# Kernel tuning notes

Measured on AMD Instinct MI355X. Metric: run time of the kernel, lower is better.

The kernel has to match this reference:

```python
"""Hybrid streaming-encoder trunk: 4 interleaved layers (A, B, A, B).

Layer i uses token mixer (i mod 2) alone, followed by a dense squared-ReLU MLP.
  A: chunked band attention. Each frame attends to its own 64-frame chunk and the
     8 previous chunks, computed per chunk against a gathered 576-key band, with a
     per-layer learned bias indexed by clipped relative distance per head.
  B: differential attention (Diff-Transformer). Two softmax maps per head, weights
     softmax1 - lambda * softmax2, per-head RMSNorm, scaled by (1 - lambda_init).
     Block-causal chunk mask, T5 bucketed relative bias (table shared by all B
     layers) added to both maps' logits; swept in 128-query blocks.
Sandwich RMSNorm around every sub-layer; the post-norm output is added to the residual.

Inputs:  x (BATCH, SEQ, D_MODEL) float32 plus parameters (see setup_inputs).
Output:  (BATCH, SEQ, D_MODEL).
"""
import math
import jax
import jax.numpy as jnp
from jax import lax

D_MODEL = 2048
BATCH = 1
SEQ = 16384
DEPTH = 4

CHUNK = 64
N_MIXERS = 2
N_A = (DEPTH + N_MIXERS - 1) // N_MIXERS
N_B = DEPTH // N_MIXERS

A_HEADS = 16
A_HEAD_DIM = D_MODEL // A_HEADS
A_LEFT_CHUNKS = 8
A_PAD = A_LEFT_CHUNKS * CHUNK
A_BAND = (A_LEFT_CHUNKS + 1) * CHUNK
A_REL_CLIP = 128

B_HEADS = 8
B_QK_DIM = D_MODEL // (2 * B_HEADS)
B_V_DIM = 2 * B_QK_DIM
Q_BLOCK = 128

T5_BUCKETS = 32
T5_MAX_DIST = 128

D_FF = 4 * D_MODEL

EPS = 1e-6
NEG_INF = -1e30


def rmsnorm(x, g):
    xf = x.astype(jnp.float32)
    y = xf * lax.rsqrt(jnp.mean(xf * xf, axis=-1, keepdims=True) + EPS)
    return (y * g.astype(jnp.float32)).astype(x.dtype)


def lambda_init_fn(layer):
    return 0.8 - 0.6 * math.exp(-0.3 * layer)


def t5_bucket(rel):
    """Bidirectional T5 bucket of rel = key_pos - query_pos (int32)."""
    half = T5_BUCKETS // 2
    max_exact = half // 2
    ret = (rel > 0).astype(jnp.int32) * half
    n = jnp.abs(rel)
    nf = jnp.maximum(n, 1).astype(jnp.float32)
    large = max_exact + (jnp.log(nf / max_exact) / math.log(T5_MAX_DIST / max_exact)
                         * (half - max_exact)).astype(jnp.int32)
    large = jnp.minimum(large, half - 1)
    return ret + jnp.where(n < max_exact, n, large)


def chunk_band_attention(h, w_qkv, w_o, rel_bias):
    b, s, _ = h.shape
    q, k, v = jnp.split(h @ w_qkv, 3, axis=-1)
    q = q.reshape(b, s, A_HEADS, A_HEAD_DIM)
    k = jnp.pad(k.reshape(b, s, A_HEADS, A_HEAD_DIM), ((0, 0), (A_PAD, 0), (0, 0), (0, 0)))
    v = jnp.pad(v.reshape(b, s, A_HEADS, A_HEAD_DIM), ((0, 0), (A_PAD, 0), (0, 0), (0, 0)))
    rel = (jnp.arange(A_BAND) - A_PAD)[None, :] - jnp.arange(CHUNK)[:, None]
    idx = jnp.clip(rel, -A_REL_CLIP, A_REL_CLIP) + A_REL_CLIP
    bias = jnp.transpose(rel_bias[idx], (2, 0, 1)).astype(jnp.float32)
    scale = A_HEAD_DIM ** -0.5
    band_offs = jnp.arange(A_BAND) - A_PAD

    def one_chunk(c):
        start = c * CHUNK
        qc = lax.dynamic_slice_in_dim(q, start, CHUNK, axis=1)
        kc = lax.dynamic_slice_in_dim(k, start, A_BAND, axis=1)
        vc = lax.dynamic_slice_in_dim(v, start, A_BAND, axis=1)
        logits = jnp.einsum('bqhd,bkhd->bhqk', qc, kc).astype(jnp.float32) * scale + bias
        valid = (start + band_offs) >= 0
        logits = jnp.where(valid[None, None, None, :], logits, NEG_INF)
        p = jax.nn.softmax(logits, axis=-1).astype(vc.dtype)
        return jnp.einsum('bhqk,bkhd->bqhd', p, vc)

    o = lax.map(one_chunk, jnp.arange(s // CHUNK))
    o = jnp.moveaxis(o, 0, 1).reshape(b, s, D_MODEL)
    return o @ w_o


def diff_attention(h, w_qkv, w_o, lam, subln_g, t5_table, lambda_init):
    b, s, _ = h.shape
    q, k, v = jnp.split(h @ w_qkv, 3, axis=-1)
    q = q.reshape(b, s, B_HEADS, 2, B_QK_DIM)
    k = k.reshape(b, s, B_HEADS, 2, B_QK_DIM)
    v = v.reshape(b, s, B_HEADS, B_V_DIM)
    lf = lam.astype(jnp.float32)
    lam_full = jnp.exp(jnp.sum(lf[0] * lf[1])) - jnp.exp(jnp.sum(lf[2] * lf[3])) + lambda_init
    scale = B_QK_DIM ** -0.5
    k_pos = jnp.arange(s)
    k_chunk = k_pos // CHUNK

    def one_block(blk):
        start = blk * Q_BLOCK
        qb = lax.dynamic_slice_in_dim(q, start, Q_BLOCK, axis=1)
        logits = jnp.einsum('bqhmd,bkhmd->bmhqk', qb, k).astype(jnp.float32) * scale
        q_pos = start + jnp.arange(Q_BLOCK)
        rel = k_pos[None, :] - q_pos[:, None]
        bias = jnp.transpose(t5_table[t5_bucket(rel)], (2, 0, 1)).astype(jnp.float32)
        allowed = k_chunk[None, :] <= (q_pos // CHUNK)[:, None]
        logits = jnp.where(allowed, logits + bias, NEG_INF)
        p = jax.nn.softmax(logits, axis=-1)
        attn = p[:, 0] - lam_full * p[:, 1]
        return jnp.einsum('bhqk,bkhe->bqhe', attn.astype(v.dtype), v)

    o = lax.map(one_block, jnp.arange(s // Q_BLOCK))
    o = jnp.moveaxis(o, 0, 1).reshape(b, s, B_HEADS, B_V_DIM)
    o = rmsnorm(o, subln_g) * (1.0 - lambda_init)
    return o.reshape(b, s, D_MODEL) @ w_o


def squared_relu_mlp(h, w_up, w_down):
    return jnp.square(jax.nn.relu(h @ w_up)) @ w_down


def setup_inputs(seed: int = 0) -> dict:
    key = jax.random.key(seed)
    ks = jax.random.split(key, 12)
    f32 = jnp.float32
    x = jax.random.normal(ks[0], (BATCH, SEQ, D_MODEL), f32)
    norm_g = 1.0 + 0.05 * jax.random.normal(ks[1], (DEPTH, 4, D_MODEL), f32)
    a_w_qkv = jax.random.normal(ks[2], (N_A, D_MODEL, 3 * D_MODEL), f32) * D_MODEL ** -0.5
    a_w_o = jax.random.normal(ks[3], (N_A, D_MODEL, D_MODEL), f32) * D_MODEL ** -0.5
    a_rel_bias = 0.5 * jax.random.normal(ks[4], (N_A, 2 * A_REL_CLIP + 1, A_HEADS), f32)
    b_w_qkv = jax.random.normal(ks[5], (N_B, D_MODEL, 3 * D_MODEL), f32) * D_MODEL ** -0.5
    b_w_o = jax.random.normal(ks[6], (N_B, D_MODEL, D_MODEL), f32) * D_MODEL ** -0.5
    b_lambda = 0.1 * jax.random.normal(ks[7], (N_B, 4, B_QK_DIM), f32)
    b_subln_g = 1.0 + 0.05 * jax.random.normal(ks[8], (N_B, B_V_DIM), f32)
    t5_bias = 0.5 * jax.random.normal(ks[9], (T5_BUCKETS, B_HEADS), f32)
    w_up = jax.random.normal(ks[10], (DEPTH, D_MODEL, D_FF), f32) * D_MODEL ** -0.5
    w_down = jax.random.normal(ks[11], (DEPTH, D_FF, D_MODEL), f32) * D_FF ** -0.5
    return {"x": x, "norm_g": norm_g, "a_w_qkv": a_w_qkv, "a_w_o": a_w_o,
            "a_rel_bias": a_rel_bias, "b_w_qkv": b_w_qkv, "b_w_o": b_w_o,
            "b_lambda": b_lambda, "b_subln_g": b_subln_g, "t5_bias": t5_bias,
            "w_up": w_up, "w_down": w_down}


def reference(x, norm_g, a_w_qkv, a_w_o, a_rel_bias, b_w_qkv, b_w_o, b_lambda,
              b_subln_g, t5_bias, w_up, w_down):
    h = x
    for layer in range(DEPTH):
        g = norm_g[layer]
        i = layer // N_MIXERS
        y = rmsnorm(h, g[0])
        if layer % N_MIXERS == 0:
            y = chunk_band_attention(y, a_w_qkv[i], a_w_o[i], a_rel_bias[i])
        else:
            y = diff_attention(y, b_w_qkv[i], b_w_o[i], b_lambda[i], b_subln_g[i],
                               t5_bias, lambda_init_fn(layer))
        h = h + rmsnorm(y, g[1])
        y = rmsnorm(h, g[2])
        h = h + rmsnorm(squared_relu_mlp(y, w_up[layer], w_down[layer]), g[3])
    return h
```

## Files before the change

kernel.hip:

```cpp
#include <hip/hip_runtime.h>
#include <hip/hip_cooperative_groups.h>
#include <cstdio>
#include <cstdint>
#include <cmath>
namespace cg = cooperative_groups;
#ifndef MK_ONE_LAUNCH
#define MK_ONE_LAUNCH 1
#endif
namespace pg8 {
#define PG8_LAS __attribute__((address_space(3)))
typedef unsigned short bf16_t;
typedef short bf16x8 __attribute__((ext_vector_type(8)));
typedef float f32x4 __attribute__((ext_vector_type(4)));
typedef unsigned u32x4 __attribute__((ext_vector_type(4)));
constexpr int BM = 256, BK = 64, HALF = 128, HTB = HALF * BK * 2  , STAGE_BYTES = 8 * HTB, NXCD = 8, WGM = 8;

__host__ __device__ __forceinline__ int lds_byte(int r, int c) { const int st = (r >> 4) * 2 + (c >> 5), rr = r & 15, cc = c & 31, ob = rr * 64 + cc * 2; return st * 1024 + (ob ^ (((ob >> 9) & 1) << 5)); }
__host__ __device__ __forceinline__ void stage_rc(int b, int& R, int& C) { const int st = b / 1024, sb = b % 1024, swz = sb ^ (((sb >> 9) & 1) << 5); R = (st >> 1) * 16 + swz / 64; C = (st & 1) * 32 + (swz % 64) / 2; }
__host__ __device__ __forceinline__ int perm32(int rho) { const int n = rho >> 4, i = rho & 15; return 8 * (i >> 2) + 4 * n + (i & 3); }

struct Unit { int pm, pn; };
struct Gemm { const bf16_t* A; const bf16_t* Bt; int M, N, K; };

struct StaticOrder {
// ... 99 lines not shown
            if (last && has_next) S.a_ready(nxt);
            if constexpr (SP2) {
            PG8_LDB(B0, 0, 0); PG8_LDB(B1, 0, 1); PG8_SCHED; PG8_LDA(At, 0, 0); PG8_STAGE(PG8_SA(1, 0), a1, voffA); PG8_STAGE(PG8_SA(1, 1), a1 + hstep, voffA);
            PG8_WAIT_V(8); PG8_WAIT_L(0); PG8_BAR; PG8_MMA(0, 0, At, B0); PG8_MMA(0, 1, At, B1); PG8_BAR; PG8_SCHED;
            PG8_LDA(At, 0, 1); PG8_STAGE(PG8_SB(0, 0), b2, voffB); PG8_STAGE(PG8_SB(0, 1), b2 + hstep, voffB);
            PG8_WAIT_V(6); PG8_WAIT_L(0); PG8_BAR; PG8_MMA(1, 0, At, B0); PG8_MMA(1, 1, At, B1); PG8_BAR; PG8_SCHED;
            PG8_LDB(B0, 1, 0); PG8_LDB(B1, 1, 1); PG8_SCHED; PG8_LDA(At, 1, 0); PG8_STAGE(PG8_SA(0, 0), a2, voffA); PG8_STAGE(PG8_SA(0, 1), a2 + hstep, voffA);
            PG8_WAIT_V(8); PG8_WAIT_L(0); PG8_BAR; PG8_MMA(0, 0, At, B0); PG8_MMA(0, 1, At, B1); PG8_BAR; PG8_SCHED;
            PG8_LDA(At, 1, 1); PG8_STAGE(PG8_SB(1, 0), b3, voffB); PG8_STAGE(PG8_SB(1, 1), b3 + hstep, voffB); (void)a3;
            PG8_WAIT_V(6); PG8_WAIT_L(0); PG8_BAR; PG8_MMA(1, 0, At, B0); PG8_MMA(1, 1, At, B1); PG8_BAR; PG8_SCHED;
            } else {
            PG8_LDB(B0, 0, 0); PG8_SCHED; PG8_LDA(At, 0, 0); PG8_STAGE(PG8_SA(1, 1), a1 + hstep, voffA);
            PG8_WAIT_L(8); PG8_BAR; PG8_WAIT_L(0); PG8_MMA(0, 0, At, B0); PG8_BAR; PG8_SCHED;
            PG8_LDB(B1, 0, 1); PG8_STAGE(PG8_SB(0, 0), b2, voffB);
            PG8_BAR; PG8_WAIT_L(0); PG8_MMA(0, 1, At, B1); PG8_BAR;
            PG8_LDA(At, 0, 1); PG8_STAGE(PG8_SA(0, 0), a2, voffA);
            PG8_BAR; PG8_WAIT_L(0); PG8_MMA(1, 0, At, B0); PG8_BAR; PG8_SCHED;
            PG8_STAGE(PG8_SB(0, 1), b2 + hstep, voffB);
            PG8_WAIT_V(6); PG8_BAR; PG8_MMA(1, 1, At, B1); PG8_BAR;
            PG8_LDB(B0, 1, 0); PG8_SCHED; PG8_LDA(At, 1, 0); PG8_STAGE(PG8_SA(0, 1), a2 + hstep, voffA);
            PG8_WAIT_L(8); PG8_BAR; PG8_WAIT_L(0); PG8_MMA(0, 0, At, B0); PG8_BAR; PG8_SCHED;
            PG8_LDB(B1, 1, 1); PG8_STAGE(PG8_SB(1, 0), b3, voffB);
            PG8_BAR; PG8_WAIT_L(0); PG8_MMA(0, 1, At, B1); PG8_BAR;
            PG8_LDA(At, 1, 1); PG8_STAGE(PG8_SA(1, 0), a3, voffA);
            PG8_BAR; PG8_WAIT_L(0); PG8_MMA(1, 0, At, B0); PG8_BAR; PG8_SCHED;
            PG8_STAGE(PG8_SB(1, 1), b3 + hstep, voffB);
            PG8_WAIT_V(6); PG8_BAR; PG8_MMA(1, 1, At, B1); PG8_BAR;
            }
        }
        if constexpr (ALIGN_EPI) { if (wr == 0) PG8_BAR; }
        if constexpr (!Epi::AFTER_DRAIN) { E(acc, cur, wr, wc, fr, fq); S.done(cur); }
        if (!has_next) break;
#pragma unroll
        for (int a = 0; a < 2; ++a)
#pragma unroll
            for (int b = 0; b < 2; ++b)
#pragma unroll
                for (int m = 0; m < 4; ++m)
#pragma unroll
                    for (int n = 0; n < 2; ++n) acc[a][b][m][n] = (f32x4){0.f, 0.f, 0.f, 0.f};
        cur = nxt; cA = nA; cB = nB; ++ui;
        if constexpr (ALIGN_EPI) { if (wr == 1) PG8_BAR; }
    }
    PG8_WAIT_V(0);
    if constexpr (!ALIGN_EPI) { if (wr == 0) PG8_BAR; }
    PG8_BAR;
    if constexpr (Epi::AFTER_DRAIN) { E.fused(acc, cur, wr, wc, fr, fq, lds, wid, lane); S.done(cur); }
#undef PG8_SA
#undef PG8_SB
#undef PG8_STAGE
#undef PG8_LDA
#undef PG8_LDB
#undef PG8_MMA
#undef PG8_WAIT_V
#undef PG8_WAIT_L
#undef PG8_BAR
#undef PG8_SCHED
}
}

constexpr int SEQ = 16384, DM = 2048, DFF = 8192, DEPTH = 4;
constexpr int QKLD = 4096;
constexpr int VTLD = SEQ;
constexpr float RMS_EPS = 1e-6f;
constexpr float LOG2E = 1.4426950408889634f;
constexpr int ONE_LAUNCH = MK_ONE_LAUNCH;
#ifndef REP_ATTA
#define REP_ATTA 1
#endif
#ifndef REP_ATTB
#define REP_ATTB 1
#endif
#ifndef REP_DMA
#define REP_DMA 1
#endif
#ifndef REP_UP
#define REP_UP 1
#endif
#ifndef REP_P0
#define REP_P0 1
#endif

constexpr size_t MiB = 1u << 20;
constexpr size_t WS_BAR = 0, BAR_BYTES = 16384;
constexpr size_t WS_TAB = 1 * MiB;
constexpr size_t WS_NORMG = 2 * MiB, WS_BLAM = 2 * MiB + 256 * 1024, WS_BSUB = 2 * MiB + 384 * 1024;
constexpr size_t WS_RS = 3 * MiB;
constexpr size_t WS_W = 16 * MiB, W_LAYER = 96 * MiB;
constexpr size_t W_QKV = 0, W_O = 24 * MiB, W_UP = 32 * MiB, W_DOWN = 64 * MiB;
constexpr size_t WS_XN = 400 * MiB;
constexpr size_t WS_QK = 464 * MiB;
constexpr size_t WS_VT = 592 * MiB;
constexpr size_t WS_O = 656 * MiB;
constexpr size_t WS_U = 464 * MiB;
constexpr size_t WS_Y = 720 * MiB;
constexpr size_t WS_HB = 784 * MiB;
constexpr size_t WS_END = 848 * MiB;

constexpr int LDS_RING = 131072, TAB_OFF = 131072, XBST_OFF = 131072 + 1024, LDS_BYTES = 131072 + 1024 + 16;

#define LAS __attribute__((address_space(3)))
typedef unsigned short bf16;
typedef unsigned v4u __attribute__((ext_vector_type(4)));
typedef unsigned v2u __attribute__((ext_vector_type(2)));
typedef float f32x4 __attribute__((ext_vector_type(4)));
typedef short bf16x8 __attribute__((ext_vector_type(8)));
#define LDS_WAIT() asm volatile("s_waitcnt lgkmcnt(0)" ::: "memory")
__device__ __forceinline__ unsigned f2bf(float f) { unsigned u = __builtin_bit_cast(unsigned, f); return (u + 0x7fffu + ((u >> 16) & 1u)) >> 16; }
__device__ __forceinline__ unsigned pk2(float lo, float hi) { return f2bf(lo) | (f2bf(hi) << 16); }
__device__ __forceinline__ float bf_lo(unsigned u) { return __builtin_bit_cast(float, u << 16); }
__device__ __forceinline__ float bf_hi(unsigned u) { return __builtin_bit_cast(float, u & 0xffff0000u); }

namespace att {
__device__ __forceinline__ bf16x8 lds_rd(unsigned addr, const int off) { bf16x8 r; asm volatile("ds_read_b128 %0, %1 offset:%2" : "=v"(r) : "v"(addr), "i"(off) : "memory"); return r; }
__device__ __forceinline__ float xmax16(float x) { float a = x, b = x; asm volatile("s_nop 1\n\tv_permlane16_swap_b32 %0, %1\n\ts_nop 1" : "+v"(a), "+v"(b)); return fmaxf(a, b); }
__device__ __forceinline__ float xmax32(float x) { float a = x, b = x; asm volatile("s_nop 1\n\tv_permlane32_swap_b32 %0, %1\n\ts_nop 1" : "+v"(a), "+v"(b)); return fmaxf(a, b); }
template <int N> __device__ __forceinline__ void lgkm_pin(bf16x8& f) { (void)f; asm volatile("s_waitcnt lgkmcnt(%0)" :: "n"(N) : "memory"); }
template <int DV, int NMAP>
__device__ __forceinline__ void attn_unit(LAS unsigned char* lds, const bf16* __restrict__ QK, const bf16* __restrict__ VT, bf16* __restrict__ O,
                                          const int q0, const int hk0, const int vrow0, const int T0, const int T1, const bool band,
                                          const float* __restrict__ tabg, const float lam, const float outscale, const float* __restrict__ subg) {
    constexpr int STAGE = NMAP * 16384 + DV * 128, NPW = STAGE / 1024 / 8;
    static_assert(NPW == 4 || NPW == 8, "stage pieces per wave");
    int tid_ = threadIdx.x; asm volatile("" : "+v"(tid_));
    const int tid = tid_, wid = __builtin_amdgcn_readfirstlane(tid >> 6), lane = tid & 63, fr = lane & 15, fq = lane >> 4;
    const int qg = (NMAP == 2) ? (wid & 3) : wid, mp = (NMAP == 2) ? (wid >> 2) : 0;
    const int q0w = q0 + 32 * qg, cw = q0w >> 6, qoff = q0w & 63;
    const int lo_w = band ? (cw - 8 > 0 ? cw - 8 : 0) : 0;
    if (tid < 256) ((LAS float*)(lds + TAB_OFF))[tid] = (tid < 255) ? tabg[tid] : 0.f;
    bf16x8 q[2][4];
#pragma unroll
    for (int qb = 0; qb < 2; ++qb)
#pragma unroll
        for (int ks = 0; ks < 4; ++ks) q[qb][ks] = *(const bf16x8*)(QK + (size_t)(q0w + 16 * qb + fr) * QKLD + (hk0 + mp) * 128 + 32 * ks + 8 * fq);
    const int sbb = lane * 16, swz = sbb ^ (((sbb >> 9) & 1) << 5), rr = swz >> 6, cc = (swz & 63) >> 1;
    unsigned vbase; const char* gbase; size_t tstep; const bool isk = wid < 4;
    if (isk) { const int s = wid * NPW, mm = s >> 4, rem = s & 15, ch = rem >> 3, stt = rem & 7, R = 16 * (stt >> 1) + rr;
        const int key = (R & ~31) + pg8::perm32(R & 31), d = 64 * ch + 32 * (stt & 1) + cc;
        vbase = (unsigned)((key * QKLD + 2048 + (hk0 + mm) * 128 + d) * 2); gbase = (const char*)QK; tstep = (size_t)64 * QKLD * 2;
    } else { const int s = (wid - 4) * NPW, dv = 16 * (s >> 1) + rr, key = 32 * (s & 1) + cc;
        vbase = (unsigned)(((vrow0 + dv) * VTLD + key) * 2); gbase = (const char*)VT; tstep = (size_t)64 * 2; }
#define ATT_CJ(j_) (isk ? (size_t)(((32 * ((j_) >> 2) + 4 * (((j_) >> 1) & 1)) * QKLD + 32 * ((j_) & 1)) * 2) : (size_t)((16 * ((j_) >> 1) * VTLD + 32 * ((j_) & 1)) * 2))
#define ATT_STAGE(t_, buf_) do { const char* gb_ = gbase + (size_t)(t_) * tstep; _Pragma("unroll") for (int j_ = 0; j_ < NPW * REP_DMA; ++j_) \
        __builtin_amdgcn_global_load_lds((const unsigned*)(gb_ + ATT_CJ(j_ % NPW) + vbase), (LAS unsigned*)(lds + (buf_) * STAGE + (wid * NPW + j_ % NPW) * 1024), 16, 0, 0); } while (0)
    const int loff = (fr * 64 + fq * 16) ^ (((fr >> 3) & 1) << 5);
    f32x4 o[DV / 16][2];
#pragma unroll
    for (int db = 0; db < DV / 16; ++db) { o[db][0] = (f32x4){0.f, 0.f, 0.f, 0.f}; o[db][1] = (f32x4){0.f, 0.f, 0.f, 0.f}; }
    float lsum[2] = {0.f, 0.f};
    const LAS float* tab = (const LAS float*)(lds + TAB_OFF);
    asm volatile("s_waitcnt vmcnt(0)" ::: "memory");
    ATT_STAGE(T0, 0);
    if ((wid >> 2) ^ (wid & 1)) __builtin_amdgcn_s_setprio(2);
    for (int t = T0; t <= T1; ++t) {
        const int cur = (t - T0) & 1;
        asm volatile("s_waitcnt vmcnt(0)" ::: "memory");
        asm volatile("s_waitcnt lgkmcnt(0)" ::: "memory"); __builtin_amdgcn_s_barrier(); asm volatile("" ::: "memory");
        const bool inr = (t >= lo_w && t <= cw);
        if (t < T1 && (isk || !inr)) ATT_STAGE(t + 1, cur ^ 1);
        if (inr) {
            const LAS unsigned char* st = lds + cur * STAGE;
            f32x4 s[4][2];
#pragma unroll
            for (int kb = 0; kb < 4; ++kb) { s[kb][0] = (f32x4){0.f, 0.f, 0.f, 0.f}; s[kb][1] = (f32x4){0.f, 0.f, 0.f, 0.f}; }
            const unsigned stk = (unsigned)(size_t)(st + mp * 16384 + loff), stv = (unsigned)(size_t)(st + NMAP * 16384 + loff);
#define ATT_KLD(i_) lds_rd(stk, (((i_) >> 2) >> 1) * 8192 + (((i_) & 3) * 2 + (((i_) >> 2) & 1)) * 1024)
#define ATT_VLD(i_) lds_rd(stv, ((((i_) % (DV / 16)) * 2) + ((i_) / (DV / 16))) * 1024)
            { bf16x8 f0 = ATT_KLD(0), f1 = ATT_KLD(1), f2 = ATT_KLD(2);
#pragma unroll
              for (int i = 0; i < 16; ++i) {
                  bf16x8 cur = f0; f0 = f1; f1 = f2; if (i + 3 < 16) f2 = ATT_KLD(i + 3);
                  if (i + 3 < 16) lgkm_pin<3>(cur); else if (i + 2 < 16) lgkm_pin<2>(cur); else if (i + 1 < 16) lgkm_pin<1>(cur); else lgkm_pin<0>(cur);
                  __builtin_amdgcn_sched_barrier(0);
                  s[i & 3][0] = __builtin_amdgcn_mfma_f32_16x16x32_bf16(cur, q[0][i >> 2], s[i & 3][0], 0, 0, 0);
                  s[i & 3][1] = __builtin_amdgcn_mfma_f32_16x16x32_bf16(cur, q[1][i >> 2], s[i & 3][1], 0, 0, 0);
                  __builtin_amdgcn_sched_barrier(0);
              } }
            if (t < T1 && !isk) ATT_STAGE(t + 1, cur ^ 1);
            bf16x8 v0 = ATT_VLD(0), v1 = ATT_VLD(1), v2 = ATT_VLD(2);
            __builtin_amdgcn_sched_barrier(0);
            if (t >= cw - 2) {
                const int tb = 64 * (t - cw + 2) + 8 * fq + 63 - qoff - fr;
// ... 44 lines not shown
        }
    }
    __builtin_amdgcn_s_setprio(0);
    asm volatile("s_waitcnt lgkmcnt(0)" ::: "memory"); __builtin_amdgcn_s_barrier(); asm volatile("" ::: "memory");
#undef ATT_STAGE
#undef ATT_CJ
    float inv[2];
#pragma unroll
    for (int qb = 0; qb < 2; ++qb) { float l = lsum[qb]; l += __shfl_xor(l, 16); l += __shfl_xor(l, 32); inv[qb] = 1.0f / l; }
    if (NMAP == 1) {
#pragma unroll
        for (int qb = 0; qb < 2; ++qb) { bf16* rowp = O + (size_t)(q0w + 16 * qb + fr) * DM + vrow0 + 4 * fq;
#pragma unroll
            for (int db = 0; db < DV / 16; ++db) { const f32x4 v = o[db][qb] * inv[qb]; v2u w; w.x = pg8::cvt_pk_bf16(v[0], v[1]); w.y = pg8::cvt_pk_bf16(v[2], v[3]); *(v2u*)(rowp + 16 * db) = w; } }
    } else {
        LAS f32x4* xch = (LAS f32x4*)(lds + qg * 32768);
        if (mp == 1) {
#pragma unroll
            for (int db = 0; db < DV / 16; ++db)
#pragma unroll
                for (int qb = 0; qb < 2; ++qb) xch[(db * 2 + qb) * 64 + lane] = o[db][qb] * (inv[qb] * lam);
        }
        asm volatile("s_waitcnt lgkmcnt(0)" ::: "memory"); __builtin_amdgcn_s_barrier(); asm volatile("" ::: "memory");
        if (mp == 0) {
            float ss[2] = {0.f, 0.f};
#pragma unroll
            for (int db = 0; db < DV / 16; ++db)
#pragma unroll
                for (int qb = 0; qb < 2; ++qb) { const f32x4 x = o[db][qb] * inv[qb] - xch[(db * 2 + qb) * 64 + lane]; o[db][qb] = x; ss[qb] += (x[0] * x[0] + x[1] * x[1]) + (x[2] * x[2] + x[3] * x[3]); if (qb == 1 && (db & 1)) asm volatile("" ::: "memory"); }
#pragma unroll
            for (int qb = 0; qb < 2; ++qb) { float v = ss[qb]; v += __shfl_xor(v, 16); v += __shfl_xor(v, 32); ss[qb] = outscale / sqrtf(v * (1.0f / DV) + RMS_EPS); }
#pragma unroll
            for (int db = 0; db < DV / 16; ++db) { const f32x4 g = *(const f32x4*)(subg + 16 * db + 4 * fq);
#pragma unroll
                for (int qb = 0; qb < 2; ++qb) { const f32x4 v = o[db][qb] * g * ss[qb]; v2u w; w.x = pg8::cvt_pk_bf16(v[0], v[1]); w.y = pg8::cvt_pk_bf16(v[2], v[3]);
                    *(v2u*)(O + (size_t)(q0w + 16 * qb + fr) * DM + vrow0 + 16 * db + 4 * fq) = w; } }
        }
        asm volatile("s_waitcnt lgkmcnt(0)" ::: "memory"); __builtin_amdgcn_s_barrier(); asm volatile("" ::: "memory");
    }
}
}

#define GAS __attribute__((address_space(1)))
__device__ __forceinline__ float wave_sum(float v) {
#pragma unroll
    for (int o = 1; o < 64; o <<= 1) v += __shfl_xor(v, o);
    return v;
}
__device__ __forceinline__ void p0_transpose_item(const float* W, int K, int N, bf16* WT, int row_off, LAS float* scr, int item, int lane) {
    const int nblk = N / 32, kb = item / nblk, nb = item % nblk, k0 = 64 * kb, n0 = 32 * nb;
#pragma unroll 8
    for (int i = 0; i < 32; ++i) { const int kk = 2 * i + (lane >> 5); scr[kk * 33 + (lane & 31)] = W[(size_t)(k0 + kk) * N + n0 + (lane & 31)]; }
    LDS_WAIT(); asm volatile("" ::: "memory");
    const int c = lane & 7;
#pragma unroll
    for (int j = 0; j < 4; ++j) { const int n = (lane >> 3) + 8 * j; const LAS float* s = scr + (8 * c) * 33 + n;
        v4u o; o.x = pk2(s[0 * 33], s[1 * 33]); o.y = pk2(s[2 * 33], s[3 * 33]); o.z = pk2(s[4 * 33], s[5 * 33]); o.w = pk2(s[6 * 33], s[7 * 33]);
        *(GAS v4u*)(WT + (size_t)(row_off + n0 + n) * K + k0 + 8 * c) = o; }
    LDS_WAIT(); asm volatile("" ::: "memory");
}
__device__ __forceinline__ void p0_transpose_item_g(const float* W, int K, int N, bf16* WT, LAS float* scr, int item, int lane, const float* gk) {
    const int nblk = N / 32, kb = item / nblk, nb = item % nblk, k0 = 64 * kb, n0 = 32 * nb;
    const int c = lane & 7;
    f32x4 g0 = {1.f, 1.f, 1.f, 1.f}, g1 = g0;
    if (gk) { g0 = *(const f32x4*)(gk + k0 + 8 * c); g1 = *(const f32x4*)(gk + k0 + 8 * c + 4); }
#pragma unroll 8
    for (int i = 0; i < 32; ++i) { const int kk = 2 * i + (lane >> 5); scr[kk * 33 + (lane & 31)] = W[(size_t)(k0 + kk) * N + n0 + (lane & 31)]; }
    LDS_WAIT(); asm volatile("" ::: "memory");
#pragma unroll
    for (int j = 0; j < 4; ++j) { const int n = (lane >> 3) + 8 * j; const LAS float* sp = scr + (8 * c) * 33 + n;
        v4u o; o.x = pk2(sp[0 * 33] * g0[0], sp[1 * 33] * g0[1]); o.y = pk2(sp[2 * 33] * g0[2], sp[3 * 33] * g0[3]); o.z = pk2(sp[4 * 33] * g1[0], sp[5 * 33] * g1[1]); o.w = pk2(sp[6 * 33] * g1[2], sp[7 * 33] * g1[3]);
        *(GAS v4u*)(WT + (size_t)(n0 + n) * K + k0 + 8 * c) = o; }
    LDS_WAIT(); asm volatile("" ::: "memory");
}
__device__ __forceinline__ int t5_bucket(int rel) {
    const int ret = rel > 0 ? 16 : 0, n = rel < 0 ? -rel : rel;
    if (n < 8) return ret + n;
    int large = 8 + (31 - __builtin_clz((unsigned)(n * n))) - 6;
    if (large > 15) large = 15;
    return ret + large;
}
template <bool HIN_BF16, bool HOUT_BF16>
__device__ __forceinline__ void norm_rows(const bf16* __restrict__ Y, const void* Hin, void* H, const float* __restrict__ gpost, float* __restrict__ RSout, int gw, int NGW, int lane) {
    for (int m = gw; m < SEQ; m += NGW) {
        f32x4 h[8];
        if (HIN_BF16) {
#pragma unroll
            for (int j = 0; j < 4; ++j) { const v4u w = *(const v4u*)((const bf16*)Hin + (size_t)m * DM + 512 * j + 8 * lane);
                h[2 * j] = (f32x4){bf_lo(w[0]), bf_hi(w[0]), bf_lo(w[1]), bf_hi(w[1])}; h[2 * j + 1] = (f32x4){bf_lo(w[2]), bf_hi(w[2]), bf_lo(w[3]), bf_hi(w[3])}; }
        } else {
            const float* hr = (const float*)Hin + (size_t)m * DM + 8 * lane;
#pragma unroll
            for (int j = 0; j < 4; ++j) { h[2 * j] = *(const f32x4*)(hr + 512 * j); h[2 * j + 1] = *(const f32x4*)(hr + 512 * j + 4); }
        }
        if (Y) {
            v4u y[4]; float ss = 0.f;
#pragma unroll
            for (int j = 0; j < 4; ++j) y[j] = *(const v4u*)(Y + (size_t)m * DM + 512 * j + 8 * lane);
#pragma unroll
            for (int j = 0; j < 4; ++j)
#pragma unroll
                for (int e = 0; e < 4; ++e) { const float a = bf_lo(y[j][e]), b = bf_hi(y[j][e]); ss += a * a + b * b; }
            const float rs = 1.0f / sqrtf(wave_sum(ss) * (1.0f / DM) + RMS_EPS);
#pragma unroll
            for (int j = 0; j < 4; ++j) { const f32x4 g0 = *(const f32x4*)(gpost + 512 * j + 8 * lane), g1 = *(const f32x4*)(gpost + 512 * j + 8 * lane + 4);
                f32x4 a = {bf_lo(y[j][0]), bf_hi(y[j][0]), bf_lo(y[j][1]), bf_hi(y[j][1])}, b = {bf_lo(y[j][2]), bf_hi(y[j][2]), bf_lo(y[j][3]), bf_hi(y[j][3])};
                h[2 * j] = h[2 * j] + a * g0 * rs; h[2 * j + 1] = h[2 * j + 1] + b * g1 * rs; }
        }
        if (HOUT_BF16) {
#pragma unroll
            for (int j = 0; j < 4; ++j) { v4u w; w.x = pk2(h[2 * j][0], h[2 * j][1]); w.y = pk2(h[2 * j][2], h[2 * j][3]); w.z = pk2(h[2 * j + 1][0], h[2 * j + 1][1]); w.w = pk2(h[2 * j + 1][2], h[2 * j + 1][3]);
                *(v4u*)((bf16*)H + (size_t)m * DM + 512 * j + 8 * lane) = w; }
        } else { float* ho = (float*)H + (size_t)m * DM + 8 * lane;
#pragma unroll
            for (int j = 0; j < 4; ++j) { *(f32x4*)(ho + 512 * j) = h[2 * j]; *(f32x4*)(ho + 512 * j + 4) = h[2 * j + 1]; } }
        if (RSout) {
            float ss = 0.f;
#pragma unroll
            for (int j = 0; j < 8; ++j) ss += (h[j][0] * h[j][0] + h[j][1] * h[j][1]) + (h[j][2] * h[j][2] + h[j][3] * h[j][3]);
            const float rs = 1.0f / sqrtf(wave_sum(ss) * (1.0f / DM) + RMS_EPS);
            if (lane == 0) RSout[m] = rs;
        }
    }
}

#define XB_TMO      128
#define XB_XCNT(j)  (256  + 64 * (j))
#define XB_XSUB(j)  (1280 + 64 * (j))
#define XB_XGEN(j)  (2304 + 64 * (j))
#define XB_TOP      3328
#define XB_TOPGEN   3392
#define XCD_BAR_WORDS 3456
#define XB_SPIN_CAP (1u << 18)

__device__ __forceinline__ unsigned xb_ld(unsigned* p)              { return __hip_atomic_load(p, __ATOMIC_RELAXED, __HIP_MEMORY_SCOPE_AGENT); }
__device__ __forceinline__ unsigned xb_add(unsigned* p, unsigned v) { return __hip_atomic_fetch_add(p, v, __ATOMIC_RELAXED, __HIP_MEMORY_SCOPE_AGENT); }
__device__ __forceinline__ unsigned xb_xcc_id() { return (unsigned)__builtin_amdgcn_s_getreg((3 << 11) | 20) & 0xFu; }
#define XB_SPIN(cond, bar) do { unsigned _sp = 0; while (cond) { __builtin_amdgcn_s_sleep(1); \
    if ((++_sp & 255u) == 0u) { if (xb_ld(&(bar)[XB_TMO])) break; if (_sp > XB_SPIN_CAP) { atomicAdd(&(bar)[XB_TMO], 1u); break; } } } } while (0)

struct XcdBarrier {
    unsigned* bar; unsigned x;
    volatile LAS unsigned* st;
};

__device__ __forceinline__ XcdBarrier xcd_barrier_post(unsigned* bar, volatile LAS unsigned* st) {
    XcdBarrier b; b.bar = bar; b.x = xb_xcc_id(); b.st = st;
    if (threadIdx.x == 0) (void)xb_add(&bar[XB_XCNT(b.x)], 1u);
    return b;
}
__device__ __forceinline__ void xcd_barrier_complete(unsigned* bar, unsigned x, unsigned& nloc, unsigned& nx) {
    const unsigned G = gridDim.x * gridDim.y * gridDim.z;
    unsigned sum, cnt, mine, sp = 0u;
    for (;;) {
        sum = 0u; cnt = 0u; mine = 0u;
#pragma unroll
        for (unsigned j = 0; j < 16; ++j) { const unsigned c = xb_ld(&bar[XB_XCNT(j)]); sum += c; cnt += (c > 0u) ? 1u : 0u; mine = (j == x) ? c : mine; }
        if (sum == G) break;
        __builtin_amdgcn_s_sleep(1);
        if ((++sp & 255u) == 0u) { if (xb_ld(&bar[XB_TMO])) break; if (sp > XB_SPIN_CAP) { atomicAdd(&bar[XB_TMO], 1u); break; } }
    }
    nloc = mine > 0u ? mine : 1u; nx = cnt > 0u ? cnt : 1u;
}

__device__ __forceinline__ void xcd_barrier(const XcdBarrier& b) {
    asm volatile("s_waitcnt vmcnt(0)" ::: "memory");
    __syncthreads();
    if (threadIdx.x == 0) {
        unsigned* bar = b.bar;
        __builtin_amdgcn_s_waitcnt(0);
        unsigned nloc = b.st[0], nx = b.st[1];
        if (nloc == 0u) { xcd_barrier_complete(bar, b.x, nloc, nx); b.st[0] = nloc; b.st[1] = nx; }
        const unsigned old = xb_add(&bar[XB_XSUB(b.x)], 1u);
        const unsigned gen = old / nloc;
        if (old + 1u == (gen + 1u) * nloc) {
            __builtin_amdgcn_fence(__ATOMIC_RELEASE, "agent");
            asm volatile("s_waitcnt vmcnt(0)" ::: "memory");
            const unsigned og = xb_add(&bar[XB_TOP], 1u);
            const unsigned tg = og / nx;
            if (og + 1u == (tg + 1u) * nx) xb_add(&bar[XB_TOPGEN], 1u);
            else XB_SPIN(xb_ld(&bar[XB_TOPGEN]) == tg, bar);
            __builtin_amdgcn_fence(__ATOMIC_ACQUIRE, "agent");
            xb_add(&bar[XB_XGEN(b.x)], 1u);
            asm volatile("s_waitcnt vmcnt(0)" ::: "memory");
        } else {
            XB_SPIN(xb_ld(&bar[XB_XGEN(b.x)]) == gen, bar);
            __builtin_amdgcn_fence(__ATOMIC_ACQUIRE, "agent");
            asm volatile("s_waitcnt vmcnt(0)" ::: "memory");
        }
    }
    __syncthreads();
}
struct Args { const float* in[12]; float* out; unsigned char* ws; float lam_init[2]; int ph_lo, ph_hi; };
static_assert(sizeof(Args) == 128, "Args has no padding");
enum { IN_X = 0, IN_NORMG, IN_AQKV, IN_AO, IN_ABIAS, IN_BQKV, IN_BO, IN_BLAM, IN_BSUB, IN_T5, IN_UP, IN_DOWN };

__global__ void __launch_bounds__(512, 2) trunk_fwd(Args a) {
    extern __shared__ __attribute__((aligned(16))) unsigned char lds_raw[];
    LAS unsigned char* lds = (LAS unsigned char*)lds_raw;
    cg::grid_group grid = cg::this_grid();
    const int wave = __builtin_amdgcn_readfirstlane((int)threadIdx.x >> 6);
    const int G = gridDim.x, bx = blockIdx.x;
#define FRESH_TID() int tid = threadIdx.x; asm volatile("" : "+v"(tid)); const int lane = tid & 63
    const int gw = bx * 8 + wave, NGW = G * 8;
#define FRESH_WS() unsigned long long wz_ = 0; asm volatile("" : "+s"(wz_)); unsigned char* ws = a.ws + wz_; bf16* XN = (bf16*)(ws + WS_XN); bf16* QK = (bf16*)(ws + WS_QK); bf16* VT = (bf16*)(ws + WS_VT); bf16* OB = (bf16*)(ws + WS_O); \
    bf16* UB = (bf16*)(ws + WS_U); bf16* YB = (bf16*)(ws + WS_Y); float* TAB = (float*)(ws + WS_TAB); const float* normg = (const float*)(ws + WS_NORMG); \
    (void)XN; (void)QK; (void)VT; (void)OB; (void)UB; (void)YB; (void)TAB; (void)normg
    if (threadIdx.x < 4) ((LAS unsigned*)(lds + XBST_OFF))[threadIdx.x] = 0u;
    __syncthreads();
    XcdBarrier xbar; xbar.bar = (unsigned*)(a.ws + WS_BAR); xbar.x = 0; xbar.st = (volatile LAS unsigned*)(lds + XBST_OFF);
    int ph = 0;
#define RUN() (a.ph_lo <= ph && ph < a.ph_hi)
#ifndef REP_SYNC
#define REP_SYNC 1
#endif
#define SEAM() do { if (a.ph_lo <= ph && ph + 1 < a.ph_hi) { if (ph == 0) { grid.sync(); xbar = xcd_barrier_post((unsigned*)(a.ws + WS_BAR), (volatile LAS unsigned*)(lds + XBST_OFF)); } else xcd_barrier(xbar); } ++ph; } while (0)

    if (RUN()) {
        FRESH_TID(); FRESH_WS();
        if (bx == 0) for (int e = tid; e < (int)(BAR_BYTES / 4); e += 512) ((unsigned*)(ws + WS_BAR))[e] = 0u;
        LAS float* scr = (LAS float*)(lds + wave * 16384);
        constexpr int I_QKV = (DM / 64) * (3 * DM / 32), I_O = (DM / 64) * (DM / 32), I_UP = (DM / 64) * (DFF / 32), I_DN = (DFF / 64) * (DM / 32), I_LAYER = I_QKV + I_O + I_UP + I_DN;
        for (int rep = 0; rep < REP_P0; ++rep)
        for (int it = gw; it < DEPTH * I_LAYER; it += NGW) {
            const int L = it / I_LAYER; int r = it % I_LAYER; const int i = L >> 1;
            bf16* wl = (bf16*)(ws + WS_W + (size_t)L * W_LAYER);
            if (r < I_QKV) { p0_transpose_item_g(((L & 1) ? a.in[IN_BQKV] : a.in[IN_AQKV]) + (size_t)i * DM * 3 * DM, DM, 3 * DM, wl + W_QKV / 2, scr, r, lane, a.in[IN_NORMG] + (size_t)(L * 4 + 0) * DM); continue; } r -= I_QKV;
            if (r < I_O) { p0_transpose_item_g(((L & 1) ? a.in[IN_BO] : a.in[IN_AO]) + (size_t)i * DM * DM, DM, DM, wl + W_O / 2, scr, r, lane, nullptr); continue; } r -= I_O;
            if (r < I_UP) { p0_transpose_item_g(a.in[IN_UP] + (size_t)L * DM * DFF, DM, DFF, wl + W_UP / 2, scr, r, lane, a.in[IN_NORMG] + (size_t)(L * 4 + 2) * DM); continue; } r -= I_UP;
            p0_transpose_item_g(a.in[IN_DOWN] + (size_t)L * DFF * DM, DFF, DM, wl + W_DOWN / 2, scr, r, lane, nullptr);
        }
        for (int e = bx * 512 + tid; e < (2 * 16 + 8) * 256; e += G * 512) {
            const int idx = e & 255, hh = e >> 8, rel = idx - 191; float v = 0.f;
            if (idx < 255) {
                if (hh < 32) { const int i = hh >> 4, h = hh & 15; const float* rb = a.in[IN_ABIAS] + (size_t)i * 257 * 16; int c = rel < -128 ? -128 : (rel > 128 ? 128 : rel);
                    v = (rb[(c + 128) * 16 + h] - rb[h]) * LOG2E; }
                else { const int h = hh - 32; const float* t5 = a.in[IN_T5]; v = (t5[t5_bucket(rel) * 8 + h] - t5[15 * 8 + h]) * LOG2E; }
            }
            TAB[e] = v;
        }
        for (int e = bx * 512 + tid; e < DEPTH * 4 * DM; e += G * 512) ((float*)(ws + WS_NORMG))[e] = a.in[IN_NORMG][e];
        for (int e = bx * 512 + tid; e < 2 * 4 * 128; e += G * 512) ((float*)(ws + WS_BLAM))[e] = a.in[IN_BLAM][e];
        for (int e = bx * 512 + tid; e < 2 * 256; e += G * 512) ((float*)(ws + WS_BSUB))[e] = a.in[IN_BSUB][e];
        norm_rows<false, true>(nullptr, a.in[IN_X], ws + WS_HB, nullptr, (float*)(ws + WS_RS), gw, NGW, lane);
    }
    SEAM();

    for (int L = 0; L < DEPTH; ++L) {
        if (RUN()) {
            FRESH_WS(); const bf16* wl = (const bf16*)(ws + WS_W + (size_t)L * W_LAYER);
            { pg8::Gemm g{(const bf16*)(ws + WS_HB), wl + W_QKV / 2, SEQ, 2 * DM, DM}; pg8::StaticOrder S; S.init(SEQ, 2 * DM, G, bx);
              pg8::EpiBf16<0> E{QK, QKLD, DM, 0.08838834764831845f * LOG2E, (const float*)(ws + WS_RS), 1};
              pg8::gemm_phase<pg8::EpiBf16<0>, pg8::StaticOrder, true, true>(lds, g, S, E); }
            { pg8::Gemm g{wl + W_QKV / 2 + (size_t)2 * DM * DM, (const bf16*)(ws + WS_HB), DM, SEQ, DM}; pg8::StaticOrder S; S.init(DM, SEQ, G, bx);
              pg8::EpiBf16<0> E{VT, VTLD, 0, 1.f, (const float*)(ws + WS_RS), 2};
              pg8::gemm_phase<pg8::EpiBf16<0>, pg8::StaticOrder, true, true>(lds, g, S, E); }
        }
        SEAM();
        if (RUN()) {
            FRESH_WS(); int u0 = bx; asm volatile("" : "+s"(u0));
            if ((L & 1) == 0) {
                const float* tabA = TAB + (size_t)(L >> 1) * 16 * 256;
                for (int rep = 0; rep < REP_ATTA; ++rep)
                for (int u = u0; u < 64 * 16; u += G) {
                    const int h = u & 15, qblk = u >> 4, c0 = 4 * qblk;
#ifndef NO_ATTA
                    att::attn_unit<128, 1>(lds, QK, VT, OB, 256 * qblk, h, 128 * h, (c0 - 8 > 0 ? c0 - 8 : 0), c0 + 3, true, tabA + h * 256, 0.f, 1.f, nullptr);
#endif
                }
            } else {
                FRESH_TID(); (void)tid;
                const int i = L >> 1;
                const float* lf = (const float*)(ws + WS_BLAM) + (size_t)i * 4 * 128;
                const float s1 = wave_sum(lf[lane] * lf[128 + lane] + lf[64 + lane] * lf[192 + lane]), s2 = wave_sum(lf[256 + lane] * lf[384 + lane] + lf[320 + lane] * lf[448 + lane]);
                const float li = a.lam_init[i], lam = expf(s1) - expf(s2) + li;
                const float* tabB = TAB + (size_t)32 * 256;
                for (int rep = 0; rep < REP_ATTB; ++rep)
                for (int u = u0; u < 128 * 8; u += G) {
                    const int h = u & 7, j = u >> 3, ii = j & 31, r = j >> 5;
                    const int qblk = (r == 0) ? 127 - ii : (r == 1) ? 64 + ii : (r == 2) ? 63 - ii : ii;
#ifndef NO_ATTB
                    att::attn_unit<256, 2>(lds, QK, VT, OB, 128 * qblk, 2 * h, 256 * h, 0, 2 * qblk + 1, false, tabB + h * 256, lam, 1.0f - li, (const float*)(ws + WS_BSUB) + (size_t)i * 256);
#endif
                }
            }
        }
        SEAM();
        if (RUN()) {
            FRESH_WS(); const bf16* wl = (const bf16*)(ws + WS_W + (size_t)L * W_LAYER);
            pg8::Gemm g{OB, wl + W_O / 2, SEQ, DM, DM}; pg8::StaticOrder S; S.init(SEQ, DM, G, bx);
            pg8::EpiBf16<0> E{YB, DM, 0, 1.f, nullptr, 0};
            pg8::gemm_phase<pg8::EpiBf16<0>, pg8::StaticOrder, true, true>(lds, g, S, E);
        }
        SEAM();
        if (RUN()) { FRESH_TID(); (void)tid; FRESH_WS(); const float* gL = normg + (size_t)L * 4 * DM; norm_rows<true, true>(YB, ws + WS_HB, ws + WS_HB, gL + DM, (float*)(ws + WS_RS), gw, NGW, lane); }
        SEAM();
        if (RUN()) {
            FRESH_WS(); const bf16* wl = (const bf16*)(ws + WS_W + (size_t)L * W_LAYER);
            for (int rep = 0; rep < REP_UP; ++rep) {
            pg8::Gemm g{(const bf16*)(ws + WS_HB), wl + W_UP / 2, SEQ, DFF, DM}; pg8::StaticOrder S; S.init(SEQ, DFF, G, bx);
            pg8::EpiBf16<2> E{UB, DFF, 0, 1.f, (const float*)(ws + WS_RS), 1};
            pg8::gemm_phase<pg8::EpiBf16<2>, pg8::StaticOrder, true, true>(lds, g, S, E);
            }
        }
        SEAM();
        if (RUN()) {
            FRESH_WS(); const bf16* wl = (const bf16*)(ws + WS_W + (size_t)L * W_LAYER);
            pg8::Gemm g{UB, wl + W_DOWN / 2, SEQ, DM, DFF}; pg8::StaticOrder S; S.init(SEQ, DM, G, bx);
            pg8::EpiBf16<0> E{YB, DM, 0, 1.f, nullptr, 0};
            pg8::gemm_phase<pg8::EpiBf16<0>, pg8::StaticOrder, true, true>(lds, g, S, E);
        }
        SEAM();
        if (RUN()) { FRESH_TID(); (void)tid; FRESH_WS(); const float* gL = normg + (size_t)L * 4 * DM; if (L + 1 < DEPTH) norm_rows<true, true>(YB, ws + WS_HB, ws + WS_HB, gL + 3 * DM, (float*)(ws + WS_RS), gw, NGW, lane);
            else norm_rows<true, false>(YB, ws + WS_HB, a.out, gL + 3 * DM, nullptr, gw, NGW, lane); }
        SEAM();
    }
#undef RUN
#undef SEAM
}
constexpr int N_PHASES = 1 + 7 * DEPTH;

extern "C" void kernel_launch(void* const* d_in, const int* in_sizes, int n_in, void* d_out, int out_size, void* d_ws, size_t ws_size, hipStream_t stream) {
    static int grid = 0;
    if (grid == 0) {
        if (n_in != 12 || in_sizes[0] != SEQ * DM || out_size != SEQ * DM || ws_size < WS_END) { fprintf(stderr, "kernel_launch: unexpected shapes (n_in %d, ws %zu); nothing launched\n", n_in, ws_size); grid = -1; return; }
        int dev = 0, cus = 0, per_cu = 0;
        if (hipGetDevice(&dev) != hipSuccess || hipDeviceGetAttribute(&cus, hipDeviceAttributeMultiprocessorCount, dev) != hipSuccess) { grid = -1; return; }
        if (hipFuncSetAttribute((const void*)trunk_fwd, hipFuncAttributeMaxDynamicSharedMemorySize, LDS_BYTES) != hipSuccess) { fprintf(stderr, "kernel_launch: hipFuncSetAttribute failed\n"); grid = -1; return; }
        if (hipOccupancyMaxActiveBlocksPerMultiprocessor(&per_cu, (const void*)trunk_fwd, 512, LDS_BYTES) != hipSuccess || per_cu < 1) { fprintf(stderr, "kernel_launch: occupancy query says %d blocks per CU\n", per_cu); per_cu = 1; }
        (void)hipGetLastError();
        grid = cus;
    }
    if (grid < 0) return;
    Args a{};
    for (int i = 0; i < 12; ++i) a.in[i] = (const float*)d_in[i];
    a.out = (float*)d_out; a.ws = (unsigned char*)d_ws;
    a.lam_init[0] = (float)(0.8 - 0.6 * exp(-0.3 * 1.0)); a.lam_init[1] = (float)(0.8 - 0.6 * exp(-0.3 * 3.0));
    if (ONE_LAUNCH) {
        a.ph_lo = 0; a.ph_hi = N_PHASES;
        void* args[] = {&a};
        hipError_t e = hipLaunchCooperativeKernel((const void*)trunk_fwd, dim3(grid), dim3(512), args, LDS_BYTES, stream);
        if (e != hipSuccess) fprintf(stderr, "kernel_launch: cooperative launch failed: %s (grid %d)\n", hipGetErrorString(e), grid);
    } else {
        for (int p = 0; p < N_PHASES; ++p) { a.ph_lo = p; a.ph_hi = p + 1; hipLaunchKernelGGL(trunk_fwd, dim3(grid), dim3(512), LDS_BYTES, stream, a); }
    }
}
```

Before: 8.975 ms.

## Remap blocks to XCD-local row ranges and use XCD-local barriers between phases

At startup each block learns its XCD and a rank within it, then derives a virtual block index so GEMM tiles and norm rows from consecutive phases land on the same XCD. Norm rows become contiguous 8-row slabs tied to that mapping. For the phases from O-projection through the down-projection, the grid-wide barrier is replaced by a barrier across only the blocks of one XCD, which is intended to cut global synchronisation cost and keep data in the local L2. This relies on the mapping being validated at runtime (256 blocks, 32 per XCD), with a fallback to global barriers. The up-projection buffer also moves to a different workspace offset.

```diff
diff --git a/kernel.hip b/kernel.hip
--- a/kernel.hip
+++ b/kernel.hip
@@ -205,7 +205,7 @@
 #endif
 
 constexpr size_t MiB = 1u << 20;
-constexpr size_t WS_BAR = 0, BAR_BYTES = 16384;
+constexpr size_t WS_BAR = 0, BAR_BYTES = 32768;
 constexpr size_t WS_TAB = 1 * MiB;
 constexpr size_t WS_NORMG = 2 * MiB, WS_BLAM = 2 * MiB + 256 * 1024, WS_BSUB = 2 * MiB + 384 * 1024;
 constexpr size_t WS_RS = 3 * MiB;
@@ -215,12 +215,12 @@
 constexpr size_t WS_QK = 464 * MiB;
 constexpr size_t WS_VT = 592 * MiB;
 constexpr size_t WS_O = 656 * MiB;
-constexpr size_t WS_U = 464 * MiB;
+constexpr size_t WS_U = 400 * MiB;
 constexpr size_t WS_Y = 720 * MiB;
 constexpr size_t WS_HB = 784 * MiB;
 constexpr size_t WS_END = 848 * MiB;
 
-constexpr int LDS_RING = 131072, TAB_OFF = 131072, XBST_OFF = 131072 + 1024, LDS_BYTES = 131072 + 1024 + 16;
+constexpr int LDS_RING = 131072, TAB_OFF = 131072, XBST_OFF = 131072 + 1024, LDS_BYTES = 131072 + 1024 + 32;
 
 #define LAS __attribute__((address_space(3)))
 typedef unsigned short bf16;
@@ -431,7 +431,8 @@
 }
 template <bool HIN_BF16, bool HOUT_BF16>
 __device__ __forceinline__ void norm_rows(const bf16* __restrict__ Y, const void* Hin, void* H, const float* __restrict__ gpost, float* __restrict__ RSout, int gw, int NGW, int lane) {
-    for (int m = gw; m < SEQ; m += NGW) {
+    const bool blk_ = (NGW == 2048); const int m0_ = blk_ ? 2048 * ((gw >> 3) & 7) + 64 * (gw >> 6) + 8 * (gw & 7) : gw, ms_ = blk_ ? 1 : NGW, me_ = blk_ ? m0_ + 8 : SEQ;
+    for (int m = m0_; m < me_; m += ms_) {
         f32x4 h[8];
         if (HIN_BF16) {
 #pragma unroll
@@ -540,6 +541,24 @@
     }
     __syncthreads();
 }
+#define XB_LSUB(j) (4096 + 64 * (j))
+#define XB_LGEN(j) (5120 + 64 * (j))
+#define XB_MISMATCH 6144
+__device__ __forceinline__ void xcd_local_barrier(const XcdBarrier& b) {
+    asm volatile("s_waitcnt vmcnt(0)" ::: "memory");
+    __syncthreads();
+    if (threadIdx.x == 0) {
+        unsigned* bar = b.bar;
+        __builtin_amdgcn_s_waitcnt(0);
+        const unsigned nloc = b.st[0];
+        const unsigned old = xb_add(&bar[XB_LSUB(b.x)], 1u), gen = old / nloc;
+        if (old + 1u == (gen + 1u) * nloc) xb_add(&bar[XB_LGEN(b.x)], 1u);
+        else XB_SPIN(xb_ld(&bar[XB_LGEN(b.x)]) == gen, bar);
+        __builtin_amdgcn_fence(__ATOMIC_ACQUIRE, "agent");
+        asm volatile("s_waitcnt vmcnt(0)" ::: "memory");
+    }
+    __syncthreads();
+}
 struct Args { const float* in[12]; float* out; unsigned char* ws; float lam_init[2]; int ph_lo, ph_hi; };
 static_assert(sizeof(Args) == 128, "Args has no padding");
 enum { IN_X = 0, IN_NORMG, IN_AQKV, IN_AO, IN_ABIAS, IN_BQKV, IN_BO, IN_BLAM, IN_BSUB, IN_T5, IN_UP, IN_DOWN };
@@ -551,11 +570,13 @@
     const int wave = __builtin_amdgcn_readfirstlane((int)threadIdx.x >> 6);
     const int G = gridDim.x, bx = blockIdx.x;
 #define FRESH_TID() int tid = threadIdx.x; asm volatile("" : "+v"(tid)); const int lane = tid & 63
-    const int gw = bx * 8 + wave, NGW = G * 8;
+    int vb = bx;
+    const int NGW = G * 8;
+#define gw (vb * 8 + wave)
 #define FRESH_WS() unsigned long long wz_ = 0; asm volatile("" : "+s"(wz_)); unsigned char* ws = a.ws + wz_; bf16* XN = (bf16*)(ws + WS_XN); bf16* QK = (bf16*)(ws + WS_QK); bf16* VT = (bf16*)(ws + WS_VT); bf16* OB = (bf16*)(ws + WS_O); \
     bf16* UB = (bf16*)(ws + WS_U); bf16* YB = (bf16*)(ws + WS_Y); float* TAB = (float*)(ws + WS_TAB); const float* normg = (const float*)(ws + WS_NORMG); \
     (void)XN; (void)QK; (void)VT; (void)OB; (void)UB; (void)YB; (void)TAB; (void)normg
-    if (threadIdx.x < 4) ((LAS unsigned*)(lds + XBST_OFF))[threadIdx.x] = 0u;
+    if (threadIdx.x < 8) ((LAS unsigned*)(lds + XBST_OFF))[threadIdx.x] = 0u;
     __syncthreads();
     XcdBarrier xbar; xbar.bar = (unsigned*)(a.ws + WS_BAR); xbar.x = 0; xbar.st = (volatile LAS unsigned*)(lds + XBST_OFF);
     int ph = 0;
@@ -563,7 +584,19 @@
 #ifndef REP_SYNC
 #define REP_SYNC 1
 #endif
-#define SEAM() do { if (a.ph_lo <= ph && ph + 1 < a.ph_hi) { if (ph == 0) { grid.sync(); xbar = xcd_barrier_post((unsigned*)(a.ws + WS_BAR), (volatile LAS unsigned*)(lds + XBST_OFF)); } else xcd_barrier(xbar); } ++ph; } while (0)
+#define XB_RANK(j) (6400 + 64 * (j))
+#define XST ((volatile LAS unsigned*)(lds + XBST_OFF))
+#define SEAM() do { if (a.ph_lo <= ph && ph + 1 < a.ph_hi) { \
+        if (ph == 0) { grid.sync(); xbar = xcd_barrier_post((unsigned*)(a.ws + WS_BAR), XST); \
+            if (threadIdx.x == 0) XST[5] = xb_add(&xbar.bar[XB_RANK(xbar.x & 7u)], 1u);                        \
+            xcd_barrier(xbar);                                                                                \
+            if (threadIdx.x == 0 && !(XST[0] == 32u && XST[1] == 8u && xbar.x < 8u && XST[5] < 32u && G == 256)) (void)xb_add(&xbar.bar[XB_MISMATCH], 1u); \
+            xcd_barrier(xbar); \
+            if (threadIdx.x == 0) XST[4] = (xb_ld(&xbar.bar[XB_MISMATCH]) == 0u) ? 1u : 2u; \
+            __syncthreads(); \
+            if (XST[4] == 1u) vb = __builtin_amdgcn_readfirstlane((int)(XST[5] * 8u + xbar.x)); } \
+        else { const int k_ = (ph - 1) % 7; const bool loc_ = (k_ >= 2 && k_ <= 5) && XST[4] == 1u; \
+            if (loc_) xcd_local_barrier(xbar); else xcd_barrier(xbar); } } ++ph; } while (0)
 
     if (RUN()) {
         FRESH_TID(); FRESH_WS();
@@ -598,16 +631,16 @@
     for (int L = 0; L < DEPTH; ++L) {
         if (RUN()) {
             FRESH_WS(); const bf16* wl = (const bf16*)(ws + WS_W + (size_t)L * W_LAYER);
-            { pg8::Gemm g{(const bf16*)(ws + WS_HB), wl + W_QKV / 2, SEQ, 2 * DM, DM}; pg8::StaticOrder S; S.init(SEQ, 2 * DM, G, bx);
+            { pg8::Gemm g{(const bf16*)(ws + WS_HB), wl + W_QKV / 2, SEQ, 2 * DM, DM}; pg8::StaticOrder S; S.init(SEQ, 2 * DM, G, vb);
               pg8::EpiBf16<0> E{QK, QKLD, DM, 0.08838834764831845f * LOG2E, (const float*)(ws + WS_RS), 1};
               pg8::gemm_phase<pg8::EpiBf16<0>, pg8::StaticOrder, true, true>(lds, g, S, E); }
-            { pg8::Gemm g{wl + W_QKV / 2 + (size_t)2 * DM * DM, (const bf16*)(ws + WS_HB), DM, SEQ, DM}; pg8::StaticOrder S; S.init(DM, SEQ, G, bx);
+            { pg8::Gemm g{wl + W_QKV / 2 + (size_t)2 * DM * DM, (const bf16*)(ws + WS_HB), DM, SEQ, DM}; pg8::StaticOrder S; S.init(DM, SEQ, G, vb);
               pg8::EpiBf16<0> E{VT, VTLD, 0, 1.f, (const float*)(ws + WS_RS), 2};
               pg8::gemm_phase<pg8::EpiBf16<0>, pg8::StaticOrder, true, true>(lds, g, S, E); }
         }
         SEAM();
         if (RUN()) {
-            FRESH_WS(); int u0 = bx; asm volatile("" : "+s"(u0));
+            FRESH_WS(); int u0 = vb; asm volatile("" : "+s"(u0));
             if ((L & 1) == 0) {
                 const float* tabA = TAB + (size_t)(L >> 1) * 16 * 256;
                 for (int rep = 0; rep < REP_ATTA; ++rep)
@@ -637,7 +670,7 @@
         SEAM();
         if (RUN()) {
             FRESH_WS(); const bf16* wl = (const bf16*)(ws + WS_W + (size_t)L * W_LAYER);
-            pg8::Gemm g{OB, wl + W_O / 2, SEQ, DM, DM}; pg8::StaticOrder S; S.init(SEQ, DM, G, bx);
+            pg8::Gemm g{OB, wl + W_O / 2, SEQ, DM, DM}; pg8::StaticOrder S; S.init(SEQ, DM, G, vb);
             pg8::EpiBf16<0> E{YB, DM, 0, 1.f, nullptr, 0};
             pg8::gemm_phase<pg8::EpiBf16<0>, pg8::StaticOrder, true, true>(lds, g, S, E);
         }
@@ -647,7 +680,7 @@
         if (RUN()) {
             FRESH_WS(); const bf16* wl = (const bf16*)(ws + WS_W + (size_t)L * W_LAYER);
             for (int rep = 0; rep < REP_UP; ++rep) {
-            pg8::Gemm g{(const bf16*)(ws + WS_HB), wl + W_UP / 2, SEQ, DFF, DM}; pg8::StaticOrder S; S.init(SEQ, DFF, G, bx);
+            pg8::Gemm g{(const bf16*)(ws + WS_HB), wl + W_UP / 2, SEQ, DFF, DM}; pg8::StaticOrder S; S.init(SEQ, DFF, G, vb);
             pg8::EpiBf16<2> E{UB, DFF, 0, 1.f, (const float*)(ws + WS_RS), 1};
             pg8::gemm_phase<pg8::EpiBf16<2>, pg8::StaticOrder, true, true>(lds, g, S, E);
             }
@@ -655,7 +688,7 @@
         SEAM();
         if (RUN()) {
             FRESH_WS(); const bf16* wl = (const bf16*)(ws + WS_W + (size_t)L * W_LAYER);
-            pg8::Gemm g{UB, wl + W_DOWN / 2, SEQ, DM, DFF}; pg8::StaticOrder S; S.init(SEQ, DM, G, bx);
+            pg8::Gemm g{UB, wl + W_DOWN / 2, SEQ, DM, DFF}; pg8::StaticOrder S; S.init(SEQ, DM, G, vb);
             pg8::EpiBf16<0> E{YB, DM, 0, 1.f, nullptr, 0};
             pg8::gemm_phase<pg8::EpiBf16<0>, pg8::StaticOrder, true, true>(lds, g, S, E);
         }
```

Measured after the change: 8.911 ms. Within noise of the previous version (-0.7%).
